# Optimization experiments

Hardware: AMD Instinct MI355X
Metric: run time of the kernel (lower is better)

The kernel has to match this reference:

```python
import math
import jax, jax.numpy as jnp
from jax import lax

D_MODEL = 1024
BATCH = 8
SEQ = 4096
DEPTH = 2

CTX_LEN = 256
GRID_W = 64
Q_BLOCK = 128
ROPE_BASE = 10000.0
EPS = 1e-6

GQA_HEADS = 8
GQA_KV_HEADS = 2
GQA_HEAD_DIM = 64
MLA_HEADS = 8
MLA_Q_RANK = 256
MLA_KV_RANK = 128
MLA_NOPE_DIM = 64
MLA_ROPE_DIM = 32
MLA_V_DIM = 64
ATTN_WIDTH = GQA_HEADS * GQA_HEAD_DIM + MLA_HEADS * MLA_V_DIM
ATTN_SPLITS = (GQA_HEADS * GQA_HEAD_DIM, GQA_KV_HEADS * GQA_HEAD_DIM, GQA_KV_HEADS * GQA_HEAD_DIM,
               MLA_Q_RANK, MLA_KV_RANK, MLA_ROPE_DIM, ATTN_WIDTH)
ATTN_IN = (GQA_HEADS + 2 * GQA_KV_HEADS) * GQA_HEAD_DIM + MLA_Q_RANK + MLA_KV_RANK + MLA_ROPE_DIM + ATTN_WIDTH
HY_WIDTH = D_MODEL
HY_ORDER = 2
HY_SHORT = 3
HY_BANDS = 16
HY_EMB = 1 + 2 * HY_BANDS
HY_FFN = 64
HY_FAST_DECAY = 0.3
HY_SLOW_DECAY = 1.5
HY_DECAY_TARGET = 1e-2


def _f32(a):
    return a.astype(jnp.float32)


def split_cols(p, sizes):
    out, start = [], 0
    for n in sizes:
        out.append(p[..., start:start + n])
        start += n
    return out


def rms_norm(x, w):
    xf = _f32(x)
    y = xf * lax.rsqrt(jnp.mean(xf * xf, axis=-1, keepdims=True) + EPS)
    return (y * _f32(w)).astype(x.dtype)


def modulate(x, norm_w, shift, scale):
    return rms_norm(x, norm_w) * (1 + scale) + shift


def axial_rope_tables(n_tokens, rot_dim):
    n_rows = n_tokens // GRID_W
    rows = jnp.repeat(jnp.arange(n_rows, dtype=jnp.int32), GRID_W)
    cols = jnp.tile(jnp.arange(GRID_W, dtype=jnp.int32), n_rows)
    quarter = rot_dim // 4
    inv_freq = ROPE_BASE ** (-jnp.arange(quarter, dtype=jnp.float32) / quarter)
    ang_r = _f32(rows)[:, None] * inv_freq
    ang_c = _f32(cols)[:, None] * inv_freq
    return (jnp.cos(ang_r), jnp.sin(ang_r), jnp.cos(ang_c), jnp.sin(ang_c))


def rotate_pairs(x, cos, sin):
    a, b = jnp.split(x, 2, axis=-1)
    return jnp.concatenate([a * cos - b * sin, b * cos + a * sin], axis=-1)


def apply_axial_rope(x, tables):
    cr, sr, cc, sc = (t[:, None, :].astype(x.dtype) for t in tables)
    xr, xc = jnp.split(x, 2, axis=-1)
    return jnp.concatenate([rotate_pairs(xr, cr, sr), rotate_pairs(xc, cc, sc)], axis=-1)


def block_attention(q, k, v, scale):
    B, Lq, Hkv, G, d = q.shape
    nb = Lq // Q_BLOCK
    kf, vf = _f32(k), _f32(v)
    qb = jnp.moveaxis(q.reshape(B, nb, Q_BLOCK, Hkv, G, d), 1, 0)

    def one_block(qi):
        s = jnp.einsum("bqhgd,bkhd->bhgqk", _f32(qi), kf) * scale
        p = jax.nn.softmax(s, axis=-1)
        return jnp.einsum("bhgqk,bkhe->bqhge", p, vf)

    o = lax.map(one_block, qb)
    return jnp.moveaxis(o, 0, 1).reshape(B, Lq, Hkv * G, v.shape[-1]).astype(v.dtype)


def attn_project(h, w_in, q_norm_w, k_norm_w, cq_norm_w, ckv_norm_w, w_uq, w_ukv, rope_a, rope_m):
    B, L, _ = h.shape
    q_a, k_a, v_a, c_q, c_kv, k_pe, gate = split_cols(h @ w_in, ATTN_SPLITS)
    q_a = rms_norm(q_a.reshape(B, L, GQA_HEADS, GQA_HEAD_DIM), q_norm_w)
    k_a = rms_norm(k_a.reshape(B, L, GQA_KV_HEADS, GQA_HEAD_DIM), k_norm_w)
    v_a = v_a.reshape(B, L, GQA_KV_HEADS, GQA_HEAD_DIM)
    q_m = (rms_norm(c_q, cq_norm_w) @ w_uq).reshape(B, L, MLA_HEADS, MLA_NOPE_DIM + MLA_ROPE_DIM)
    kv_m = (rms_norm(c_kv, ckv_norm_w) @ w_ukv).reshape(B, L, MLA_HEADS, MLA_NOPE_DIM + MLA_V_DIM)
    q_nope, q_pe = q_m[..., :MLA_NOPE_DIM], q_m[..., MLA_NOPE_DIM:]
    k_nope, v_m = kv_m[..., :MLA_NOPE_DIM], kv_m[..., MLA_NOPE_DIM:]
    k_pe = k_pe.reshape(B, L, 1, MLA_ROPE_DIM)
    if rope_a is not None:
        q_a = apply_axial_rope(q_a, rope_a)
        k_a = apply_axial_rope(k_a, rope_a)
        q_pe = apply_axial_rope(q_pe, rope_m)
        k_pe = apply_axial_rope(k_pe, rope_m)
    q_m = jnp.concatenate([q_nope, q_pe], axis=-1)
    k_m = jnp.concatenate([k_nope, jnp.broadcast_to(k_pe, (B, L, MLA_HEADS, MLA_ROPE_DIM))], axis=-1)
    return q_a, k_a, v_a, q_m, k_m, v_m, gate


def attn_mixer(h_lat, h_ctx, w_in, q_norm_w, k_norm_w, cq_norm_w, ckv_norm_w, w_uq, w_ukv, w_out, with_ctx_out):
    L = h_lat.shape[1]
    rope_a = axial_rope_tables(L, GQA_HEAD_DIM)
    rope_m = axial_rope_tables(L, MLA_ROPE_DIM)
    lq_a, lk_a, lv_a, lq_m, lk_m, lv_m, l_gate = attn_project(
        h_lat, w_in, q_norm_w, k_norm_w, cq_norm_w, ckv_norm_w, w_uq, w_ukv, rope_a, rope_m)
    cq_a, ck_a, cv_a, cq_m, ck_m, cv_m, c_gate = attn_project(
        h_ctx, w_in, q_norm_w, k_norm_w, cq_norm_w, ckv_norm_w, w_uq, w_ukv, None, None)

    def mix(q_a, q_m, gate, k_a, v_a, k_m, v_m):
        B, Lq = q_a.shape[:2]
        o_a = block_attention(q_a.reshape(B, Lq, GQA_KV_HEADS, GQA_HEADS // GQA_KV_HEADS, GQA_HEAD_DIM),
                              k_a, v_a, GQA_HEAD_DIM ** -0.5)
        o_m = block_attention(q_m[:, :, :, None, :], k_m, v_m, (MLA_NOPE_DIM + MLA_ROPE_DIM) ** -0.5)
        o = jnp.concatenate([o_a.reshape(B, Lq, -1), o_m.reshape(B, Lq, -1)], axis=-1)
        return (o * jax.nn.silu(gate)) @ w_out

    y_lat = mix(lq_a, lq_m, l_gate,
                jnp.concatenate([ck_a, lk_a], axis=1), jnp.concatenate([cv_a, lv_a], axis=1),
                jnp.concatenate([ck_m, lk_m], axis=1), jnp.concatenate([cv_m, lv_m], axis=1))
    y_ctx = mix(cq_a, cq_m, c_gate, ck_a, cv_a, ck_m, cv_m) if with_ctx_out else None
    return y_lat, y_ctx


def hyena_filters(L, w1, b1, w2, b2, w3, b3, freq):
    t = jnp.linspace(0.0, 1.0, L, dtype=jnp.float32)[:, None]
    w = (2.0 * math.pi / L) * jnp.arange(L, dtype=jnp.float32)[:, None]
    bands = jnp.linspace(1e-4, HY_BANDS - 1, HY_BANDS, dtype=jnp.float32)
    emb = jnp.concatenate([t, jnp.cos(w * bands), -jnp.sin(w * bands)], axis=-1)
    hid = jnp.sin(_f32(freq) * (emb @ _f32(w1) + _f32(b1)))
    hid = jnp.sin(_f32(freq) * (hid @ _f32(w2) + _f32(b2)))
    h = (hid @ _f32(w3) + _f32(b3)).reshape(L, HY_ORDER, 2, HY_WIDTH)
    max_decay = math.log(HY_DECAY_TARGET) / HY_FAST_DECAY
    min_decay = math.log(HY_DECAY_TARGET) / HY_SLOW_DECAY
    deltas = jnp.linspace(min_decay, max_decay, HY_WIDTH, dtype=jnp.float32)
    h = h * jnp.exp(-t * jnp.abs(deltas))[:, None, None, :]
    fwd, bwd = h[:, :, 0], h[:, :, 1]
    kern = jnp.concatenate([fwd, jnp.zeros((1, HY_ORDER, HY_WIDTH), jnp.float32), bwd[:0:-1]], axis=0)
    kern = kern / jnp.sum(jnp.abs(kern), axis=0, keepdims=True)
    return jnp.fft.rfft(kern, axis=0)


def long_conv(u, k_f, skip):
    L = u.shape[1]
    uf = _f32(u)
    y = jnp.fft.irfft(jnp.fft.rfft(uf, n=2 * L, axis=1) * k_f, n=2 * L, axis=1)[:, :L]
    return (y + uf * _f32(skip)).astype(u.dtype)


def short_conv(u, w, b):
    L = u.shape[1]
    pad = HY_SHORT // 2
    up = jnp.pad(u, ((0, 0), (pad, pad), (0, 0)))
    return sum(up[:, j:j + L] * w[j] for j in range(HY_SHORT)) + b


def hyena_mixer(h, w_in, conv_w, conv_b, f_w1, f_b1, f_w2, f_b2, f_w3, f_b3, freq, skip, w_out):
    L = h.shape[1]
    p = h @ w_in
    u = short_conv(p[..., :(HY_ORDER + 1) * HY_WIDTH], conv_w, conv_b)
    gate = p[..., (HY_ORDER + 1) * HY_WIDTH:]
    parts = jnp.split(u, HY_ORDER + 1, axis=-1)
    k_f = hyena_filters(L, f_w1, f_b1, f_w2, f_b2, f_w3, f_b3, freq)
    z = parts[0]
    for o in range(HY_ORDER):
        z = parts[o + 1] * long_conv(z, k_f[:, o], skip[o])
    return (z * jax.nn.silu(gate)) @ w_out


def setup_inputs(seed: int = 0) -> dict:
    key = jax.random.key(seed)
    ks = jax.random.split(key, 32)
    n_attn = (DEPTH + 1) // 2
    n_hy = DEPTH // 2
    f32 = jnp.float32

    def nrm(k, shape, fan_in):
        return jax.random.normal(k, shape, f32) * fan_in ** -0.5

    def gain(k, shape):
        return 1.0 + 0.05 * jax.random.normal(k, shape, f32)

    def small(k, shape, s=0.02):
        return s * jax.random.normal(k, shape, f32)

    return {
        "x": jax.random.normal(ks[0], (BATCH, SEQ, D_MODEL), f32),
        "c": jax.random.normal(ks[1], (BATCH, D_MODEL), f32),
        "ctx": jax.random.normal(ks[2], (BATCH, CTX_LEN, D_MODEL), f32),
        "c_ctx": jax.random.normal(ks[3], (D_MODEL,), f32),
        "ada_w": nrm(ks[4], (DEPTH, D_MODEL, 3 * D_MODEL), D_MODEL),
        "ada_b": small(ks[5], (DEPTH, 3 * D_MODEL)),
        "norm_w": gain(ks[6], (DEPTH, D_MODEL)),
        "attn_w_in": nrm(ks[7], (n_attn, D_MODEL, ATTN_IN), D_MODEL),
        "attn_q_norm": gain(ks[8], (n_attn, GQA_HEAD_DIM)),
        "attn_k_norm": gain(ks[9], (n_attn, GQA_HEAD_DIM)),
        "mla_q_norm": gain(ks[10], (n_attn, MLA_Q_RANK)),
        "mla_kv_norm": gain(ks[11], (n_attn, MLA_KV_RANK)),
        "mla_w_uq": nrm(ks[12], (n_attn, MLA_Q_RANK, MLA_HEADS * (MLA_NOPE_DIM + MLA_ROPE_DIM)), MLA_Q_RANK),
        "mla_w_ukv": nrm(ks[13], (n_attn, MLA_KV_RANK, MLA_HEADS * (MLA_NOPE_DIM + MLA_V_DIM)), MLA_KV_RANK),
        "attn_w_out": nrm(ks[14], (n_attn, ATTN_WIDTH, D_MODEL), ATTN_WIDTH),
        "hy_w_in": nrm(ks[15], (n_hy, D_MODEL, (HY_ORDER + 2) * HY_WIDTH), D_MODEL),
        "hy_conv_w": nrm(ks[16], (n_hy, HY_SHORT, (HY_ORDER + 1) * HY_WIDTH), HY_SHORT),
        "hy_conv_b": small(ks[17], (n_hy, (HY_ORDER + 1) * HY_WIDTH)),
        "hy_ffn_w1": nrm(ks[18], (n_hy, HY_EMB, HY_FFN), HY_EMB),
        "hy_ffn_b1": small(ks[19], (n_hy, HY_FFN), 0.1),
        "hy_ffn_w2": nrm(ks[20], (n_hy, HY_FFN, HY_FFN), HY_FFN),
        "hy_ffn_b2": small(ks[21], (n_hy, HY_FFN), 0.1),
        "hy_ffn_w3": nrm(ks[22], (n_hy, HY_FFN, HY_ORDER * 2 * HY_WIDTH), HY_FFN),
        "hy_ffn_b3": small(ks[23], (n_hy, HY_ORDER * 2 * HY_WIDTH), 0.1),
        "hy_freq": gain(ks[24], (n_hy, HY_FFN)),
        "hy_skip": small(ks[25], (n_hy, HY_ORDER, HY_WIDTH), 0.1),
        "hy_w_out": nrm(ks[26], (n_hy, HY_WIDTH, D_MODEL), HY_WIDTH),
        "final_norm_w": gain(ks[27], (D_MODEL,)),
    }


def reference(x, c, ctx, c_ctx, ada_w, ada_b, norm_w, attn_w_in, attn_q_norm, attn_k_norm,
              mla_q_norm, mla_kv_norm, mla_w_uq, mla_w_ukv, attn_w_out, hy_w_in, hy_conv_w, hy_conv_b,
              hy_ffn_w1, hy_ffn_b1, hy_ffn_w2, hy_ffn_b2, hy_ffn_w3, hy_ffn_b3, hy_freq, hy_skip,
              hy_w_out, final_norm_w):
    last_attn = (DEPTH - 1) - ((DEPTH - 1) % 2)
    s_lat = jax.nn.silu(c)
# ... rest of the reference not shown
```

## Files before the change

### kernel.hip

```cpp
#include <hip/hip_runtime.h>
#include <hip/hip_cooperative_groups.h>
#include <cstdio>
#include <cstdint>
namespace cg = cooperative_groups;

#ifndef MK_LAUNCHES
#define MK_LAUNCHES 1
#endif

#ifndef PROBE_REPEAT
#define PROBE_REPEAT -1
#endif
#ifndef DBG_SKIP
#define DBG_SKIP 0
#endif
#define DEV __device__ __forceinline__
typedef unsigned short bf16_t;
typedef short bf16x8 __attribute__((ext_vector_type(8)));
typedef short s16x4 __attribute__((ext_vector_type(4)));
typedef float f32x16 __attribute__((ext_vector_type(16)));
typedef float f32x4 __attribute__((ext_vector_type(4)));
typedef float f32x2 __attribute__((ext_vector_type(2)));
typedef unsigned u32x4 __attribute__((ext_vector_type(4)));
typedef unsigned u32x2 __attribute__((ext_vector_type(2)));
// ... 849 lines not shown
        }
        float mx = p0[0];
#pragma unroll
        for (int r = 1; r < 16; ++r) mx = fmaxf(mx, p0[r]);
#pragma unroll
        for (int r = 0; r < 16; ++r) mx = fmaxf(mx, p1[r]);
        mx = fmaxf(mx, __shfl_xor(mx, 32));
        const float m_new = fmaxf(m_run, mx);
        const float alpha = __builtin_amdgcn_exp2f(m_run - m_new);
        m_run = m_new;
        float ls = 0.f;
#pragma unroll
        for (int r = 0; r < 16; ++r) { p0[r] = __builtin_amdgcn_exp2f(p0[r] - m_new); p1[r] = __builtin_amdgcn_exp2f(p1[r] - m_new); ls += p0[r] + p1[r]; }
        l_run = l_run * alpha + ls;
#pragma unroll
        for (int r = 0; r < 16; ++r) { o0[r] *= alpha; o1[r] *= alpha; }
        u32x4 pw[4];
        pw[0] = (u32x4){pk2(p0[0], p0[1]), pk2(p0[2], p0[3]), pk2(p0[4], p0[5]), pk2(p0[6], p0[7])};
        pw[1] = (u32x4){pk2(p0[8], p0[9]), pk2(p0[10], p0[11]), pk2(p0[12], p0[13]), pk2(p0[14], p0[15])};
        pw[2] = (u32x4){pk2(p1[0], p1[1]), pk2(p1[2], p1[3]), pk2(p1[4], p1[5]), pk2(p1[6], p1[7])};
        pw[3] = (u32x4){pk2(p1[8], p1[9]), pk2(p1[10], p1[11]), pk2(p1[12], p1[13]), pk2(p1[14], p1[15])};
#pragma unroll
        for (int s = 0; s < 4; ++s) {
            const bf16x8 pb = __builtin_bit_cast(bf16x8, pw[s]);
#pragma unroll
            for (int dt = 0; dt < 2; ++dt) {
                const char* vp = b_ + vt_off + s * 16 * VRS + dt * 64;
                const s16x4 lo = __builtin_bit_cast(s16x4, __builtin_amdgcn_ds_read_tr16_b64_v4i16((LAS s16x4*)vp));
                const s16x4 hh = __builtin_bit_cast(s16x4, __builtin_amdgcn_ds_read_tr16_b64_v4i16((LAS s16x4*)(vp + 8 * VRS)));
                const bf16x8 vf = (bf16x8){lo[0], lo[1], lo[2], lo[3], hh[0], hh[1], hh[2], hh[3]};
                if (dt == 0) o0 = __builtin_amdgcn_mfma_f32_32x32x16_bf16(vf, pb, o0, 0, 0, 0);
                else o1 = __builtin_amdgcn_mfma_f32_32x32x16_bf16(vf, pb, o1, 0, 0, 0);
            }
        }
        if (more) A_STORE((t + 1) & 1);
        __syncthreads();
    }
#undef A_LOAD
#undef A_STORE
    const float lt = l_run + __shfl_xor(l_run, 32); const float inv = 1.0f / lt;
    const size_t tok = (size_t)(b * SEQ + q0 + wid * 32 + l31);
#pragma unroll
    for (int dt = 0; dt < 2; ++dt)
#pragma unroll
        for (int g = 0; g < 4; ++g) { const int d = 32 * dt + 8 * g + 4 * hi; const size_t off = tok * 1024 + ocol + d;
            const u32x2 gw = *(const u32x2*)(Gt + off);
            const f32x16& oo = dt ? o1 : o0;
            u32x2 w; w.x = pk2(oo[4 * g] * inv * lo_bf(gw.x), oo[4 * g + 1] * inv * hi_bf(gw.x)); w.y = pk2(oo[4 * g + 2] * inv * lo_bf(gw.y), oo[4 * g + 3] * inv * hi_bf(gw.y));
            *(u32x2*)(OG + off) = w; }
}

DEV float max3f_s(float a, float b, float c) { float r; asm("v_max3_f32 %0, %1, %2, %3" : "=v"(r) : "v"(a), "v"(b), "v"(c)); return r; }
DEV float max2f_s(float a, float b) { float r; asm("v_max_f32_e32 %0, %1, %2" : "=v"(r) : "v"(a), "v"(b)); return r; }
DEV float fadd_s(float a, float b) { float r; asm("v_add_f32_e32 %0, %1, %2" : "=v"(r) : "v"(a), "v"(b)); return r; }
DEV float sum8_after_trans(float a, float b, float c, float d, float e, float f, float g, float h) {
    float r, t;
    asm("s_nop 0\n\tv_add_f32_e32 %0, %2, %3\n\tv_add_f32_e32 %1, %4, %5\n\tv_add_f32_e32 %0, %0, %6\n\tv_add_f32_e32 %1, %1, %7\n\tv_add_f32_e32 %0, %0, %8\n\tv_add_f32_e32 %1, %1, %9\n\tv_add_f32_e32 %0, %0, %1"
        : "=&v"(r), "=&v"(t) : "v"(a), "v"(b), "v"(c), "v"(d), "v"(e), "v"(f), "v"(g), "v"(h));
    return r;
}
DEV float swapmax32(float v) { auto rr = __builtin_amdgcn_permlane32_swap(__float_as_uint(v), __float_as_uint(v), false, false); return fmaxf(__uint_as_float(rr[0]), __uint_as_float(rr[1])); }
DEV float swapsum32(float v) { auto rr = __builtin_amdgcn_permlane32_swap(__float_as_uint(v), __float_as_uint(v), false, false); return __uint_as_float(rr[0]) + __uint_as_float(rr[1]); }
template <int DQK>
DEV void attn_unit2(char* lds, const bf16_t* __restrict__ Q, int ldq, int qcol, const bf16_t* __restrict__ Kp, int ldk, int kcol, const bf16_t* __restrict__ Vp, int ldv, int vcol,
                    const bf16_t* __restrict__ Gt, bf16_t* OG, int ocol, int b, int q0) {
    constexpr int KRS = (DQK + 8) * 2, KB = 64 * KRS, VRS = 192, VB = 64 * VRS, NKS = DQK / 16, KCH = DQK / 8, VOFF = 2 * KB;
    constexpr float THR = 8.0f;
    constexpr int NT = LK / 64;
    const int tid = TID(), lane = tid & 63, wid = tid >> 6, l31 = lane & 31, hi = lane >> 5;
    bf16x8 qf[NKS];
    { const bf16_t* qp = Q + (size_t)(b * SEQ + q0 + wid * 32 + l31) * ldq + qcol + hi * 8;
#pragma unroll
        for (int ks = 0; ks < NKS; ++ks) qf[ks] = *(const bf16x8*)(qp + ks * 16); }
    const bf16_t* kbase = Kp + (size_t)b * LK * ldk + kcol; const bf16_t* vbase = Vp + (size_t)b * LK * ldv + vcol;
    constexpr bool K2 = (KCH * 64 > 512);
    const bool k2 = K2 && (tid + 512 < KCH * 64);
    const int kr0 = tid / KCH, kc0 = tid % KCH, kr1 = k2 ? (tid + 512) / KCH : kr0, kc1 = k2 ? (tid + 512) % KCH : kc0;
    const int vr = tid >> 3, vc = tid & 7;
    u32x4 skX0, skX1 = {0u, 0u, 0u, 0u}, svX;
#define A_LOADK(t, S) do { const int tt_ = (t) < NT ? (t) : NT - 1; const size_t kp_ = (size_t)tt_ * 64; sk##S##0 = *(const u32x4*)(kbase + (kp_ + kr0) * ldk + kc0 * 8); if (K2) sk##S##1 = *(const u32x4*)(kbase + (kp_ + kr1) * ldk + kc1 * 8); } while (0)
#define A_LOADV(t, S) do { const int tt_ = (t) < NT ? (t) : NT - 1; sv##S = *(const u32x4*)(vbase + ((size_t)tt_ * 64 + vr) * ldv + vc * 8); } while (0)
#define A_STOREK(slot, S) do { char* b_ = lds + (slot) * KB; *(u32x4*)(b_ + kr0 * KRS + kc0 * 16) = sk##S##0; if (K2) *(u32x4*)(b_ + kr1 * KRS + kc1 * 16) = sk##S##1; } while (0)
#define A_STOREV(slot, S) do { *(u32x4*)(lds + VOFF + (slot) * VB + vr * VRS + vc * 16) = sv##S; } while (0)
    f32x16 o0, o1, negm;
#pragma unroll
    for (int r = 0; r < 16; ++r) { o0[r] = 0.f; o1[r] = 0.f; negm[r] = 0.f; }
    asm volatile("" : "+v"(negm));
    float mhat = 0.f, l_run = 0.f;
    const int g1 = (lane >> 4) & 1, tq = (lane & 15) >> 2, tp = lane & 3;
    const int vt_off = VOFF + (4 * hi + tq) * VRS + (16 * g1 + 4 * tp) * 2;
    const int kf_off = l31 * KRS + hi * 16;
#define A_QK(P0, P1, slot) do { const char* kb_ = lds + (slot) * KB + kf_off; \
        _Pragma("unroll") for (int ks = 0; ks < NKS; ++ks) { \
            const bf16x8 ka = *(const bf16x8*)(kb_ + ks * 32); const bf16x8 kb2 = *(const bf16x8*)(kb_ + 32 * KRS + ks * 32); \
            if (ks == 0) { P0 = __builtin_amdgcn_mfma_f32_32x32x16_bf16(ka, qf[0], negm, 0, 0, 0); P1 = __builtin_amdgcn_mfma_f32_32x32x16_bf16(kb2, qf[0], negm, 0, 0, 0); } \
            else { P0 = __builtin_amdgcn_mfma_f32_32x32x16_bf16(ka, qf[ks], P0, 0, 0, 0); P1 = __builtin_amdgcn_mfma_f32_32x32x16_bf16(kb2, qf[ks], P1, 0, 0, 0); } } } while (0)
    A_LOADK(0, X); A_LOADV(0, X); A_STOREK(0, X); A_STOREV(0, X); A_LOADK(1, X); A_STOREK(1, X);
    __syncthreads();
    f32x16 pA0, pA1, pB0, pB1;
#pragma unroll
    for (int r = 0; r < 16; ++r) { pB0[r] = 0.f; pB1[r] = 0.f; }
    A_QK(pA0, pA1, 0);
#define A_STEP(P0, P1, N0, N1, t, SL, SS) do { \
        A_LOADK((t) + 2, SL); A_LOADV((t) + 1, SL); \
        __builtin_amdgcn_s_setprio(1); A_QK(N0, N1, ((t) + 1) & 1); __builtin_amdgcn_s_setprio(0); \
        float a_ = fmaxf(fmaxf(P0[0], P0[1]), P1[0]), c_ = fmaxf(fmaxf(P0[2], P0[3]), P1[1]); a_ = fmaxf(fmaxf(a_, P1[2]), P1[3]); \
        _Pragma("unroll") for (int r = 4; r < 16; r += 4) { a_ = fmaxf(fmaxf(a_, P0[r]), P0[r + 1]); c_ = fmaxf(fmaxf(c_, P0[r + 2]), P0[r + 3]); a_ = fmaxf(fmaxf(a_, P1[r]), P1[r + 1]); c_ = fmaxf(fmaxf(c_, P1[r + 2]), P1[r + 3]); } \
        const float rm = swapmax32(fmaxf(a_, c_)); \
        if ((t) == 0 || __any(rm > THR)) { \
            const float dl = ((t) == 0) ? rm : fmaxf(rm, 0.f); mhat += dl; \
            _Pragma("unroll") for (int r = 0; r < 16; ++r) { P0[r] -= dl; P1[r] -= dl; N0[r] -= dl; N1[r] -= dl; } \
            if ((t) != 0) { const float f = __builtin_amdgcn_exp2f(-dl); l_run *= f; _Pragma("unroll") for (int r = 0; r < 16; ++r) { o0[r] *= f; o1[r] *= f; } } \
            _Pragma("unroll") for (int r = 0; r < 16; ++r) negm[r] = -mhat; asm volatile("" : "+v"(negm)); } \
        _Pragma("unroll") for (int r = 0; r < 16; ++r) { P0[r] = __builtin_amdgcn_exp2f(P0[r]); P1[r] = __builtin_amdgcn_exp2f(P1[r]); } \
        { const float q0_ = sum8_after_trans(P0[0], P0[1], P0[2], P0[3], P0[4], P0[5], P0[6], P0[7]), q1_ = sum8_after_trans(P0[8], P0[9], P0[10], P0[11], P0[12], P0[13], P0[14], P0[15]); \
          const float q2_ = sum8_after_trans(P1[0], P1[1], P1[2], P1[3], P1[4], P1[5], P1[6], P1[7]), q3_ = sum8_after_trans(P1[8], P1[9], P1[10], P1[11], P1[12], P1[13], P1[14], P1[15]); \
          l_run += (q0_ + q1_) + (q2_ + q3_); } \
        u32x4 pw[4]; \
        pw[0] = (u32x4){pk2(P0[0], P0[1]), pk2(P0[2], P0[3]), pk2(P0[4], P0[5]), pk2(P0[6], P0[7])}; \
        pw[1] = (u32x4){pk2(P0[8], P0[9]), pk2(P0[10], P0[11]), pk2(P0[12], P0[13]), pk2(P0[14], P0[15])}; \
        pw[2] = (u32x4){pk2(P1[0], P1[1]), pk2(P1[2], P1[3]), pk2(P1[4], P1[5]), pk2(P1[6], P1[7])}; \
        pw[3] = (u32x4){pk2(P1[8], P1[9]), pk2(P1[10], P1[11]), pk2(P1[12], P1[13]), pk2(P1[14], P1[15])}; \
        { const char* vb_ = lds + ((t) & 1) * VB + vt_off; \
        _Pragma("unroll") for (int s = 0; s < 4; ++s) { const bf16x8 pb = __builtin_bit_cast(bf16x8, pw[s]); \
            _Pragma("unroll") for (int dt = 0; dt < 2; ++dt) { const char* vp = vb_ + s * 16 * VRS + dt * 64; \
                const s16x4 lo = __builtin_bit_cast(s16x4, __builtin_amdgcn_ds_read_tr16_b64_v4i16((LAS s16x4*)vp)); \
                const s16x4 hh = __builtin_bit_cast(s16x4, __builtin_amdgcn_ds_read_tr16_b64_v4i16((LAS s16x4*)(vp + 8 * VRS))); \
                const bf16x8 vf = (bf16x8){lo[0], lo[1], lo[2], lo[3], hh[0], hh[1], hh[2], hh[3]}; \
                if (dt == 0) o0 = __builtin_amdgcn_mfma_f32_32x32x16_bf16(vf, pb, o0, 0, 0, 0); else o1 = __builtin_amdgcn_mfma_f32_32x32x16_bf16(vf, pb, o1, 0, 0, 0); } } } \
        A_STOREK((t) & 1, SS); A_STOREV(((t) + 1) & 1, SS); \
        __syncthreads(); } while (0)
    for (int t = 0; t < NT; t += 2) {
        A_STEP(pA0, pA1, pB0, pB1, t, X, X);
        A_STEP(pB0, pB1, pA0, pA1, t + 1, X, X);
    }
#undef A_STEP
#undef A_QK
#undef A_LOADK
#undef A_LOADV
#undef A_STOREK
#undef A_STOREV
    const float inv = 1.0f / swapsum32(l_run);
    const size_t tok = (size_t)(b * SEQ + q0 + wid * 32 + l31);
#pragma unroll
    for (int dt = 0; dt < 2; ++dt)
#pragma unroll
        for (int g = 0; g < 4; ++g) { const int d = 32 * dt + 8 * g + 4 * hi; const size_t off = tok * 1024 + ocol + d;
            const u32x2 gw = *(const u32x2*)(Gt + off);
            const f32x16& oo = dt ? o1 : o0;
            u32x2 w; w.x = pk2(oo[4 * g] * inv * lo_bf(gw.x), oo[4 * g + 1] * inv * hi_bf(gw.x)); w.y = pk2(oo[4 * g + 2] * inv * lo_bf(gw.y), oo[4 * g + 3] * inv * hi_bf(gw.y));
            *(u32x2*)(OG + off) = w; }
}

DEV void phase_attn(char* lds, const Params& p) {
    const bf16_t* QA = (const bf16_t*)(p.ws + WS_QA); const bf16_t* KA = (const bf16_t*)(p.ws + WS_KA); const bf16_t* VA = (const bf16_t*)(p.ws + WS_VA);
    const bf16_t* QM = (const bf16_t*)(p.ws + WS_QM); const bf16_t* KM = (const bf16_t*)(p.ws + WS2_KM); const bf16_t* VM = (const bf16_t*)(p.ws + WS2_VM);
    const bf16_t* G = (const bf16_t*)(p.ws + WS_G); bf16_t* OG = (bf16_t*)(p.ws + WS2_OG);
    const int vblk = (gridDim.x % 8 == 0) ? (int)((blockIdx.x % 8) * (gridDim.x / 8) + blockIdx.x / 8) : (int)blockIdx.x;
    for (int u = vblk; u < 2048; u += gridDim.x) {
        const int type = u >> 10, rem = u & 1023, b = rem >> 7, h = (rem >> 4) & 7, qb = rem & 15;
        if (type == 0) attn_unit2<64>(lds, QA, 512, h * 64, KA, 128, (h >> 2) * 64, VA, 128, (h >> 2) * 64, G, OG, h * 64, b, qb * 256);
        else attn_unit2<96>(lds, QM, 768, h * 96, KM, 768, h * 96, VM, 512, h * 64, G, OG, 512 + h * 64, b, qb * 256);
    }
}

constexpr int CV_PADL = 192, CV_ROW = 4488, CV_RS = CV_ROW * 2;
constexpr int CV_UB = 8 * CV_RS;
constexpr int CV_FS = 16416;
DEV void conv_load_filter(char* lds, const bf16_t* gr) {
    const int tid = TID();
#pragma unroll
    for (int rnd = 0; rnd < 2; ++rnd) {
        const int ch = tid + rnd * 512;
        const u32x4 a = *(const u32x4*)(gr + ch * 8);
        u32x4 bq = {0u, 0u, 0u, 0u}; if (ch + 1 < 1024) bq = *(const u32x4*)(gr + ch * 8 + 8);
        const unsigned w[8] = {a.x, a.y, a.z, a.w, bq.x, bq.y, bq.z, bq.w};
        char* f = lds + CV_UB + ch * 16;
        *(u32x4*)(f) = a;
        u32x4 c1, c2, c3;
        c1.x = __builtin_amdgcn_alignbit(w[1], w[0], 16); c1.y = __builtin_amdgcn_alignbit(w[2], w[1], 16); c1.z = __builtin_amdgcn_alignbit(w[3], w[2], 16); c1.w = __builtin_amdgcn_alignbit(w[4], w[3], 16);
        c2 = (u32x4){w[1], w[2], w[3], w[4]};
        c3.x = __builtin_amdgcn_alignbit(w[2], w[1], 16); c3.y = __builtin_amdgcn_alignbit(w[3], w[2], 16); c3.z = __builtin_amdgcn_alignbit(w[4], w[3], 16); c3.w = __builtin_amdgcn_alignbit(w[5], w[4], 16);
        *(u32x4*)(f + CV_FS) = c1; *(u32x4*)(f + 2 * CV_FS) = c2; *(u32x4*)(f + 3 * CV_FS) = c3;
    }
}
DEV void sconv4(const bf16_t* px, int t, float w0, float w1, float w2, float bias, float* u) {
    const u32x2 mid = *(const u32x2*)(px + t);
    const float pm = (t > 0) ? bf2f(px[t - 1]) : 0.f, pp = (t + 4 < SEQ) ? bf2f(px[t + 4]) : 0.f;
    const float q0 = lo_bf(mid.x), q1 = hi_bf(mid.x), q2 = lo_bf(mid.y), q3 = hi_bf(mid.y);
    u[0] = w0 * pm + w1 * q0 + w2 * q1 + bias; u[1] = w0 * q0 + w1 * q1 + w2 * q2 + bias; u[2] = w0 * q1 + w1 * q2 + w2 * q3 + bias; u[3] = w0 * q2 + w1 * q3 + w2 * pp + bias;
}
template <bool V0, bool V1>
DEV void conv_step(const char* lds, f32x16 (&acc)[2][2], const int (&a_off)[2], const int (&b_off)[2], int d) {
    bf16x8 fa[2][4];
#pragma unroll
    for (int mt = 0; mt < 2; ++mt)
#pragma unroll
        for (int ks = 0; ks < 4; ++ks) { const char* ap = lds + a_off[mt] - 128 * d + ks * 32;
            const u32x2 lo = *(const u32x2*)ap, hh = *(const u32x2*)(ap + 8);
            fa[mt][ks] = __builtin_bit_cast(bf16x8, (u32x4){lo.x, lo.y, hh.x, hh.y}); }
#pragma unroll
    for (int n = 0; n < 2; ++n) {
        if ((n == 0 && V0) || (n == 1 && V1)) {
#pragma unroll
            for (int ks = 0; ks < 4; ++ks) { const bf16x8 fb = *(const bf16x8*)(lds + b_off[n] - 128 * d + ks * 32);
#pragma unroll
                for (int mt = 0; mt < 2; ++mt) acc[n][mt] = __builtin_amdgcn_mfma_f32_32x32x16_bf16(fa[mt][ks], fb, acc[n][mt], 0, 0, 0); }
        }
    }
}
struct ConvFrags { bf16x8 a[6], b0[4], b1[4]; };
DEV void conv_load_frags(ConvFrags& F, const char* lds, int a_off0, int a_off0h, int b_off0, int b_off1, int d) {
#pragma unroll
    for (int j = 0; j < 6; ++j) { const u32x2 lo = *(const u32x2*)(lds + a_off0 - 128 * d + (j - 2) * 32), hh = *(const u32x2*)(lds + a_off0h - 128 * d + (j - 2) * 32);
        F.a[j] = __builtin_bit_cast(bf16x8, (u32x4){lo.x, lo.y, hh.x, hh.y}); }
#pragma unroll
    for (int ks = 0; ks < 4; ++ks) { F.b0[ks] = *(const bf16x8*)(lds + b_off0 - 128 * d + ks * 32); F.b1[ks] = *(const bf16x8*)(lds + b_off1 - 128 * d + ks * 32); }
}
DEV void conv_mfma_frags(const ConvFrags& F, f32x16 (&acc)[2][2]) {
#pragma unroll
    for (int ks = 0; ks < 4; ++ks) {
        acc[0][0] = __builtin_amdgcn_mfma_f32_32x32x16_bf16(F.a[ks + 2], F.b0[ks], acc[0][0], 0, 0, 0);
        acc[0][1] = __builtin_amdgcn_mfma_f32_32x32x16_bf16(F.a[ks], F.b0[ks], acc[0][1], 0, 0, 0);
        acc[1][0] = __builtin_amdgcn_mfma_f32_32x32x16_bf16(F.a[ks + 2], F.b1[ks], acc[1][0], 0, 0, 0);
        acc[1][1] = __builtin_amdgcn_mfma_f32_32x32x16_bf16(F.a[ks], F.b1[ks], acc[1][1], 0, 0, 0);
    }
}
DEV void conv_mfma_loop(const char* lds, f32x16 (&acc)[2][2], int wid, int lane) {
    const int l31 = lane & 31, hi = lane >> 5;
#pragma unroll
    for (int a = 0; a < 2; ++a)
#pragma unroll
        for (int b = 0; b < 2; ++b)
#pragma unroll
            for (int r = 0; r < 16; ++r) acc[a][b][r] = 0.f;
    int a_off[2];
#pragma unroll
    for (int mt = 0; mt < 2; ++mt) { const int r = l31 + 32 * mt, q = (4 - (r & 3)) & 3; a_off[mt] = CV_UB + q * CV_FS + (4096 - r - q + 8 * hi) * 2; }
    int b_off[2];
#pragma unroll
    for (int n = 0; n < 2; ++n) { const int nt = 2 * wid + n; b_off[n] = (l31 & 7) * CV_RS + (CV_PADL + 64 * (4 * nt + (l31 >> 3)) + 8 * hi) * 2; }
    const int dlo = 8 * wid - 63;
#pragma unroll
    for (int j = 0; j < 4; ++j) conv_step<true, false>(lds, acc, a_off, b_off, dlo + j);
    ConvFrags F0, F1; const int d0 = dlo + 4; int a_hi = a_off[0] + 8; asm volatile("" : "+v"(a_hi));
    conv_load_frags(F0, lds, a_off[0], a_hi, b_off[0], b_off[1], d0);
#pragma unroll 1
    for (int j = 0; j < 31; ++j) { const int d = d0 + 2 * j;
        conv_load_frags(F1, lds, a_off[0], a_hi, b_off[0], b_off[1], d + 1); __builtin_amdgcn_sched_barrier(0);
        conv_mfma_frags(F0, acc); __builtin_amdgcn_sched_barrier(0);
        conv_load_frags(F0, lds, a_off[0], a_hi, b_off[0], b_off[1], d + 2); __builtin_amdgcn_sched_barrier(0);
        conv_mfma_frags(F1, acc); __builtin_amdgcn_sched_barrier(0); }
    conv_mfma_frags(F0, acc);
#pragma unroll
    for (int j = 0; j < 4; ++j) conv_step<false, true>(lds, acc, a_off, b_off, dlo + 67 + j);
}
DEV void conv_unit(char* lds, const Params& p, int c) {
    const int tid = TID(), lane = tid & 63, wid = tid >> 6, l31 = lane & 31, hi = lane >> 5;
    const bf16_t* PT = (const bf16_t*)(p.ws + WS_PT); const bf16_t* GR = (const bf16_t*)(p.ws + WS_GR); const float* ssum = (const float*)(p.ws + WS_SSUM);
    bf16_t* OG2 = (bf16_t*)(p.ws + WS_OG2);
    for (int i = tid; i < 8 * 98; i += 512) { const int b = i / 98, j = i % 98;
        const int e = (j < 48) ? j * 4 : (CV_PADL + SEQ + (j - 48) * 4); *(u32x2*)(lds + b * CV_RS + e * 2) = (u32x2){0u, 0u}; }
    { const float w0 = p.conv_w[c], w1 = p.conv_w[3072 + c], w2 = p.conv_w[6144 + c], bias = p.conv_b[c];
        for (int i = tid; i < 8 * 1024; i += 512) { const int b = i >> 10, t = (i & 1023) * 4; float u[4];
            sconv4(PT + ((size_t)(b * 4096 + c)) * 4096, t, w0, w1, w2, bias, u);
            u32x2 w; w.x = pk2(u[0], u[1]); w.y = pk2(u[2], u[3]); *(u32x2*)(lds + b * CV_RS + (CV_PADL + t) * 2) = w; } }
    conv_load_filter(lds, GR + (size_t)c * 8192);
    __syncthreads();
    f32x16 acc[2][2];
    conv_mfma_loop(lds, acc, wid, lane);
    __syncthreads();
    { const float invs = 1.0f / ssum[c], sk = p.skip[c];
        const float w0 = p.conv_w[1024 + c], w1 = p.conv_w[3072 + 1024 + c], w2 = p.conv_w[6144 + 1024 + c], bias = p.conv_b[1024 + c];
        const int b = l31 & 7;
#pragma unroll
        for (int n = 0; n < 2; ++n) { const int i = 4 * (2 * wid + n) + (l31 >> 3);
#pragma unroll
            for (int mt = 0; mt < 2; ++mt)
#pragma unroll
                for (int g = 0; g < 4; ++g) { const int t = 64 * i + 32 * mt + 8 * g + 4 * hi; float x1[4];
                    sconv4(PT + ((size_t)(b * 4096 + 1024 + c)) * 4096, t, w0, w1, w2, bias, x1);
                    char* up = lds + b * CV_RS + (CV_PADL + t) * 2; const u32x2 vw = *(const u32x2*)up;
                    const float z0 = x1[0] * (acc[n][mt][4 * g] * invs + sk * lo_bf(vw.x)), z1 = x1[1] * (acc[n][mt][4 * g + 1] * invs + sk * hi_bf(vw.x));
                    const float z2 = x1[2] * (acc[n][mt][4 * g + 2] * invs + sk * lo_bf(vw.y)), z3 = x1[3] * (acc[n][mt][4 * g + 3] * invs + sk * hi_bf(vw.y));
                    u32x2 w; w.x = pk2(z0, z1); w.y = pk2(z2, z3); *(u32x2*)up = w; } } }
    conv_load_filter(lds, GR + (size_t)(1024 + c) * 8192);
    __syncthreads();
    conv_mfma_loop(lds, acc, wid, lane);
    { const float invs = 1.0f / ssum[1024 + c], sk = p.skip[1024 + c];
        const float w0 = p.conv_w[2048 + c], w1 = p.conv_w[3072 + 2048 + c], w2 = p.conv_w[6144 + 2048 + c], bias = p.conv_b[2048 + c];
        const int b = l31 & 7;
#pragma unroll
        for (int n = 0; n < 2; ++n) { const int i = 4 * (2 * wid + n) + (l31 >> 3);
#pragma unroll
            for (int mt = 0; mt < 2; ++mt)
#pragma unroll
                for (int g = 0; g < 4; ++g) { const int t = 64 * i + 32 * mt + 8 * g + 4 * hi; float x2[4];
                    sconv4(PT + ((size_t)(b * 4096 + 2048 + c)) * 4096, t, w0, w1, w2, bias, x2);
                    const u32x2 zw = *(const u32x2*)(lds + b * CV_RS + (CV_PADL + t) * 2);
                    const u32x2 gw = *(const u32x2*)(PT + ((size_t)(b * 4096 + 3072 + c)) * 4096 + t);
                    const float y0 = x2[0] * (acc[n][mt][4 * g] * invs + sk * lo_bf(zw.x)) * silu(lo_bf(gw.x)), y1 = x2[1] * (acc[n][mt][4 * g + 1] * invs + sk * hi_bf(zw.x)) * silu(hi_bf(gw.x));
                    const float y2 = x2[2] * (acc[n][mt][4 * g + 2] * invs + sk * lo_bf(zw.y)) * silu(lo_bf(gw.y)), y3 = x2[3] * (acc[n][mt][4 * g + 3] * invs + sk * hi_bf(zw.y)) * silu(hi_bf(gw.y));
                    u32x2 w; w.x = pk2(y0, y1); w.y = pk2(y2, y3); *(u32x2*)(OG2 + ((size_t)(b * 1024 + c)) * 4096 + t) = w; } } }
    __syncthreads();
}

struct Raw3 { u32x2 mid; unsigned halo; };
DEV Raw3 ld_raw3(const bf16_t* px, int t) {
    Raw3 r; r.mid = *(const u32x2*)(px + t);
    const unsigned a = px[t - 1], b = px[t + 4];
    r.halo = (t > 0 ? a : 0u) | ((t + 4 < SEQ ? b : 0u) << 16);
    return r;
}
DEV void sconv_raw(const Raw3& r, float w0, float w1, float w2, float bias, float* u) {
// ... 436 lines not shown
```

Measured before the change: 2.178 ms.

## Add software-pipelined GQA attention unit with lazy softmax rescaling

Adds a new attention inner loop for the GQA heads. It triple-buffers K and V tiles through direct global-to-LDS DMA and interleaves the QK MFMAs, exp2, and PV MFMAs across two score buffers. The running max is only bumped when the row max exceeds a threshold, which skips most output rescales, and the output is written through an LDS staging area for coalesced gated stores. The aim is to hide memory latency and cut softmax overhead, at the cost of heavy hand-scheduled inline asm that must stay correct. Only the GQA heads use the new path; the MLA heads keep the old unit.

```diff
diff --git a/kernel.hip b/kernel.hip
--- a/kernel.hip
+++ b/kernel.hip
@@ -1025,6 +1025,209 @@
             *(u32x2*)(OG + off) = w; }
 }
 
+namespace at3 {
+typedef LAS const char* lds_cptr;
+constexpr int SLOTV = 8192;
+DEV void glds16(const void* gsrc, unsigned lds_dst) { unsigned keep;
+    asm volatile("s_mov_b32 %0, m0\n\ts_mov_b32 m0, %2\n\ts_nop 0\n\tglobal_load_lds_dwordx4 %1, off\n\ts_mov_b32 m0, %0" : "=&s"(keep) : "v"(gsrc), "s"(lds_dst) : "memory"); }
+DEV float fsub_s(float a, float b) { float r; asm("v_sub_f32_e32 %0, %1, %2" : "=v"(r) : "v"(a), "v"(b)); return r; }
+DEV s16x4 vtr(lds_cptr p) { return __builtin_bit_cast(s16x4, __builtin_amdgcn_ds_read_tr16_b64_v4i16((LAS s16x4*)p)); }
+DEV void kload2(bf16x8* kf, lds_cptr kp, int j) { kf[2 * j] = *(const LAS bf16x8*)(kp + j * 2048); kf[2 * j + 1] = *(const LAS bf16x8*)(kp + j * 2048 + 512); }
+DEV float rowmax(const f32x16& p0, const f32x16& p1) {
+    float a = max3f_s(p0[0], p0[1], p1[0]), b = max3f_s(p0[2], p0[3], p1[1]); a = max3f_s(a, p1[2], p1[3]);
+#pragma unroll
+    for (int r = 4; r < 16; r += 4) { a = max3f_s(a, p0[r], p0[r + 1]); b = max3f_s(b, p0[r + 2], p0[r + 3]); a = max3f_s(a, p1[r], p1[r + 1]); b = max3f_s(b, p1[r + 2], p1[r + 3]); }
+    const float m = max2f_s(a, b);
+    auto rr = __builtin_amdgcn_permlane32_swap(__float_as_uint(m), __float_as_uint(m), false, false);
+    return max2f_s(__uint_as_float(rr[0]), __uint_as_float(rr[1]));
+}
+DEV void pv(f32x16* o, int vb, bf16x8 pa0, bf16x8 pa1, bf16x8 pa2, bf16x8 pa3) {
+#pragma unroll
+    for (int d0 = 0; d0 < 2; ++d0) { s16x4 lo[4], hi[4];
+#pragma unroll
+        for (int ks = 0; ks < 4; ++ks) {
+            asm volatile("ds_read_b64_tr_b16 %0,%1 offset:%c2" : "=&v"(lo[ks]) : "v"(vb), "i"(d0 * 4096 + ks * 1024) : "memory");
+            asm volatile("ds_read_b64_tr_b16 %0,%1 offset:%c2" : "=&v"(hi[ks]) : "v"(vb), "i"(d0 * 4096 + ks * 1024 + 512) : "memory"); }
+        asm volatile("s_waitcnt lgkmcnt(0)" ::: "memory"); __builtin_amdgcn_sched_barrier(0);
+#define AT_PK(k) (bf16x8){lo[k][0], lo[k][1], lo[k][2], lo[k][3], hi[k][0], hi[k][1], hi[k][2], hi[k][3]}
+        o[d0] = __builtin_amdgcn_mfma_f32_32x32x16_bf16(pa0, AT_PK(0), o[d0], 0, 0, 0);
+        o[d0] = __builtin_amdgcn_mfma_f32_32x32x16_bf16(pa1, AT_PK(1), o[d0], 0, 0, 0);
+        o[d0] = __builtin_amdgcn_mfma_f32_32x32x16_bf16(pa2, AT_PK(2), o[d0], 0, 0, 0);
+        o[d0] = __builtin_amdgcn_mfma_f32_32x32x16_bf16(pa3, AT_PK(3), o[d0], 0, 0, 0);
+#undef AT_PK
+    }
+}
+#define AT_SBAR() __builtin_amdgcn_sched_barrier(0)
+#define AT_WAIT_BAR(N) asm volatile("s_waitcnt vmcnt(%c0) lgkmcnt(0)\n\ts_barrier" :: "i"(N) : "memory")
+#define AT_MFMA(a, b, c) __builtin_amdgcn_mfma_f32_32x32x16_bf16(a, b, c, 0, 0, 0)
+
+template <int DQK>
+DEV void attn_unit3(char* shm, const bf16_t* __restrict__ Q, int ldq, int qcol, const bf16_t* __restrict__ Kp, int ldk, int kcol, const bf16_t* __restrict__ Vp, int ldv, int vcol,
+                    const bf16_t* __restrict__ Gt, bf16_t* OG, int ocol, int b, int q0) {
+    constexpr int NKS = DQK / 16, KD = (DQK > 64) ? 2 : 1, SLOTK = DQK * 128;
+    constexpr int L_K = 0, L_V = 3 * SLOTK, L_WS = L_V + 3 * SLOTV, L_OST = L_WS + 8 * 256;
+    constexpr int NT = LK / 64;
+    constexpr float THRL = 8.0f;
+    const int tid = TID(), lane = tid & 63, r32 = lane & 31, hi = lane >> 5; const int wid = __builtin_amdgcn_readfirstlane(tid >> 6);
+    const bf16_t* Qw = Q + (size_t)(b * SEQ + q0 + wid * 32) * ldq + qcol;
+    const bf16_t* Kh = Kp + (size_t)b * LK * ldk + kcol; const bf16_t* Vh = Vp + (size_t)b * LK * ldv + vcol;
+    const unsigned lds0 = (unsigned)(uintptr_t)shm;
+    float* wsf = (float*)(shm + L_WS) + wid * 64;
+    const bf16_t* ksrc = Kh + (size_t)lane * ldk + wid * 8;
+    const int k2el = (8 + (wid & 3) - wid) * 8;
+    const bf16_t* vsrc = Vh + (size_t)(16 * (wid & 3) + (lane >> 2)) * ldv + (wid >> 2) * 32 + (lane & 3) * 8;
+    const unsigned kdst = lds0 + L_K + wid * 1024, kdst2 = lds0 + L_K + (8 + (wid & 3)) * 1024, vdst = lds0 + L_V + wid * 1024;
+#define KOFF(sl) ((DQK == 64) ? (sl) : ((sl) + ((sl) >> 1)))
+#define DMA_K(t, sl) do { const bf16_t* s_ = ksrc + (size_t)(t) * 64 * ldk; glds16(s_, (unsigned)__builtin_amdgcn_readfirstlane(kdst + KOFF(sl))); \
+        if (KD == 2) glds16(s_ + k2el, (unsigned)__builtin_amdgcn_readfirstlane(kdst2 + KOFF(sl))); } while (0)
+#define DMA_V(t, sl) glds16(vsrc + (size_t)(t) * 64 * ldv, (unsigned)__builtin_amdgcn_readfirstlane(vdst + (sl)))
+    const int vb0 = (int)(lds0 + L_V) + ((lane >> 4) & 1) * 32 + (lane & 3) * 8 + (4 * hi + ((lane & 15) >> 2)) * 64;
+    bf16x8 kf[2 * NKS];
+    const lds_cptr shm3 = (lds_cptr)shm; const lds_cptr kp0 = shm3 + L_K + hi * 1024 + r32 * 16;
+    const lds_cptr vp0 = shm3 + L_V + ((lane >> 4) & 1) * 32 + (lane & 3) * 8 + (4 * hi + ((lane & 15) >> 2)) * 64;
+    DMA_K(0, 0); DMA_V(0, 0); DMA_K(1, SLOTV);
+    bf16x8 qr[NKS];
+#pragma unroll
+    for (int d0 = 0; d0 < NKS; ++d0) qr[d0] = *(const bf16x8*)(Qw + (size_t)r32 * ldq + d0 * 16 + hi * 8);
+    float mhat = 0.f, l_reg = 0.f; f32x16 o[2]; o[0] = f32x16{}; o[1] = f32x16{}; f32x16 negm = f32x16{}; asm volatile("" : "+v"(negm));
+    bool resc = false;
+#define RESC() do { if (resc) { asm volatile("s_waitcnt lgkmcnt(0)" ::: "memory"); \
+        _Pragma("unroll") for (int d_ = 0; d_ < 2; ++d_) _Pragma("unroll") for (int r = 0; r < 16; ++r) o[d_][r] *= wsf[crow(r, hi)]; } } while (0)
+    f32x16 pA0, pA1, pB0, pB1;
+    int sl_prev = 0, sl_cur = 0, sl_next = SLOTV;
+#define ROT() do { sl_prev = sl_cur; sl_cur = sl_next; sl_next = (sl_next == 2 * SLOTV) ? 0 : sl_next + SLOTV; } while (0)
+    DMA_K(2, 2 * SLOTV);
+    AT_WAIT_BAR(1 + 2 * KD);
+    {
+#pragma unroll
+        for (int d0 = 0; d0 < NKS; ++d0) {
+            const bf16x8 b0 = *(const LAS bf16x8*)(kp0 + d0 * 2048); const bf16x8 b1 = *(const LAS bf16x8*)(kp0 + d0 * 2048 + 512);
+            if (d0 == 0) { pA0 = AT_MFMA(b0, qr[0], negm); pA1 = AT_MFMA(b1, qr[0], negm); } else { pA0 = AT_MFMA(b0, qr[d0], pA0); pA1 = AT_MFMA(b1, qr[d0], pA1); } }
+        asm volatile("s_nop 15\n\ts_nop 7" : "+v"(pA0), "+v"(pA1));
+        const float rm = rowmax(pA0, pA1);
+        mhat = fadd_s(mhat, rm);
+#pragma unroll
+        for (int r = 0; r < 16; ++r) { pA0[r] = fsub_s(pA0[r], rm); pA1[r] = fsub_s(pA1[r], rm); }
+#pragma unroll
+        for (int r = 0; r < 16; ++r) negm[r] = -mhat;
+        asm volatile("" : "+v"(negm));
+#pragma unroll
+        for (int r = 0; r < 16; ++r) pA0[r] = __builtin_amdgcn_exp2f(pA0[r]);
+#pragma unroll
+        for (int r = 0; r < 16; ++r) pA1[r] = __builtin_amdgcn_exp2f(pA1[r]);
+    }
+    AT_WAIT_BAR(0);
+    DMA_K(3, 0); DMA_V(1, SLOTV);
+    ROT();
+#pragma unroll
+    for (int j = 0; j < NKS; ++j) kload2(kf, kp0 + KOFF(sl_cur), j);
+    AT_WAIT_BAR(KD + 1);
+    s16x4 vlo[8], vhi[8]; u32x4 pw0, pw1, pw2, pw3;
+#define PKW(P, B) pk2(P[B], P[B + 1])
+#define PAF(k) __builtin_bit_cast(bf16x8, pw##k)
+#define VFR(i) (bf16x8){vlo[i][0], vlo[i][1], vlo[i][2], vlo[i][3], vhi[i][0], vhi[i][1], vhi[i][2], vhi[i][3]}
+#define PIN(x) asm volatile("" : "+v"(x))
+#define MX3(a, b, c) __builtin_fmaxf(__builtin_fmaxf((a), (b)), (c))
+#define GAPA(MF, A0, A1, A2, A3, W0, W1, PW) do { MF; sacc += A0; sacc += A1; sacc += A2; sacc += A3; PIN(sacc); W0; W1; PIN(PW); AT_SBAR(); } while (0)
+#define EX(v) __builtin_amdgcn_exp2f(v)
+#define GAPB(MF, X, B) do { MF; X[B] = EX(X[B]); X[B + 1] = EX(X[B + 1]); X[B + 2] = EX(X[B + 2]); X[B + 3] = EX(X[B + 3]); PIN(X); AT_SBAR(); } while (0)
+#define VRD(i) do { vlo[i] = vtr(vp_ + (((i) >> 2) * 4096 + ((i) & 3) * 1024)); vhi[i] = vtr(vp_ + (((i) >> 2) * 4096 + ((i) & 3) * 1024 + 512)); } while (0)
+#define KRD(G, j) do { if (G) { kload2(kf, kp0 + KOFF(sl_next), j); AT_SBAR(); } } while (0)
+#define STEP(C0, C1, P0, P1, t, GK, GV, GL) do { AT_SBAR(); \
+    const lds_cptr vp_ = vp0 + sl_prev; \
+    VRD(0); AT_SBAR(); float sacc = (P0[0] + P0[1]); \
+    GAPA(C0 = AT_MFMA(kf[0], qr[0], negm), P0[2], P0[3], P0[4], P0[5], pw0[0] = PKW(P0, 0), pw0[1] = PKW(P0, 2), pw0); \
+    VRD(4); AT_SBAR(); GAPA(C1 = AT_MFMA(kf[1], qr[0], negm), P0[6], P0[7], P0[8], P0[9], pw0[2] = PKW(P0, 4), pw0[3] = PKW(P0, 6), pw0); \
+    VRD(1); AT_SBAR(); GAPA(C0 = AT_MFMA(kf[2], qr[1], C0), P0[10], P0[11], P0[12], P0[13], pw1[0] = PKW(P0, 8), pw1[1] = PKW(P0, 10), pw1); \
+    VRD(5); AT_SBAR(); GAPA(C1 = AT_MFMA(kf[3], qr[1], C1), P0[14], P0[15], P1[0], P1[1], pw1[2] = PKW(P0, 12), pw1[3] = PKW(P0, 14), pw1); \
+    VRD(2); AT_SBAR(); GAPA(C0 = AT_MFMA(kf[4], qr[2], C0), P1[2], P1[3], P1[4], P1[5], pw2[0] = PKW(P1, 0), pw2[1] = PKW(P1, 2), pw2); \
+    VRD(6); AT_SBAR(); GAPA(C1 = AT_MFMA(kf[5], qr[2], C1), P1[6], P1[7], P1[8], P1[9], pw2[2] = PKW(P1, 4), pw2[3] = PKW(P1, 6), pw2); \
+    VRD(3); AT_SBAR(); GAPA(C0 = AT_MFMA(kf[6], qr[3], C0), P1[10], P1[11], P1[12], P1[13], pw3[0] = PKW(P1, 8), pw3[1] = PKW(P1, 10), pw3); \
+    VRD(7); AT_SBAR(); GAPA(C1 = AT_MFMA(kf[7], qr[3], C1), P1[14], P1[15], 0.f, 0.f, pw3[2] = PKW(P1, 12), pw3[3] = PKW(P1, 14), pw3); \
+    if (NKS == 6) { C0 = AT_MFMA(kf[8 % (2 * NKS)], qr[4 % NKS], C0); AT_SBAR(); C1 = AT_MFMA(kf[9 % (2 * NKS)], qr[4 % NKS], C1); AT_SBAR(); \
+                    C0 = AT_MFMA(kf[10 % (2 * NKS)], qr[5 % NKS], C0); AT_SBAR(); C1 = AT_MFMA(kf[11 % (2 * NKS)], qr[5 % NKS], C1); AT_SBAR(); } \
+    l_reg += sacc; \
+    if (GK) { DMA_K((t) + 3, sl_cur); } if (GV) { DMA_V((t) + 1, sl_next); } \
+    { float a = MX3(C0[0], C0[1], C1[0]), b_ = MX3(C0[2], C0[3], C1[1]); a = MX3(a, C1[2], C1[3]); \
+      _Pragma("unroll") for (int r = 4; r < 16; r += 4) { a = MX3(a, C0[r], C0[r + 1]); b_ = MX3(b_, C0[r + 2], C0[r + 3]); a = MX3(a, C1[r], C1[r + 1]); b_ = MX3(b_, C1[r + 2], C1[r + 3]); } \
+      float rm = __builtin_fmaxf(a, b_); { auto rr = __builtin_amdgcn_permlane32_swap(__float_as_uint(rm), __float_as_uint(rm), false, false); rm = __builtin_fmaxf(__uint_as_float(rr[0]), __uint_as_float(rr[1])); } \
+      resc = false; \
+      if (__builtin_expect(__any(rm > THRL), 0)) { const float dl = __builtin_fmaxf(rm, 0.f); mhat += dl; \
+        _Pragma("unroll") for (int r = 0; r < 16; ++r) { C0[r] -= dl; C1[r] -= dl; } \
+        _Pragma("unroll") for (int r = 0; r < 16; ++r) negm[r] = -mhat; asm volatile("" : "+v"(negm)); \
+        const float f = __builtin_amdgcn_exp2f(-dl); l_reg *= f; if (hi == 0) wsf[r32] = f; resc = true; } } \
+    AT_SBAR(); \
+    GAPB(o[0] = AT_MFMA(PAF(0), VFR(0), o[0]), C0, 0); \
+    GAPB(o[1] = AT_MFMA(PAF(0), VFR(4), o[1]), C0, 4); \
+    KRD(GL, 0); GAPB(o[0] = AT_MFMA(PAF(1), VFR(1), o[0]), C0, 8); \
+    KRD(GL, 1); GAPB(o[1] = AT_MFMA(PAF(1), VFR(5), o[1]), C0, 12); \
+    KRD(GL, 2); GAPB(o[0] = AT_MFMA(PAF(2), VFR(2), o[0]), C1, 0); \
+    KRD(GL, 3); GAPB(o[1] = AT_MFMA(PAF(2), VFR(6), o[1]), C1, 4); \
+    if (NKS == 6) KRD(GL, 4 % NKS); GAPB(o[0] = AT_MFMA(PAF(3), VFR(3), o[0]), C1, 8); \
+    if (NKS == 6) KRD(GL, 5 % NKS); GAPB(o[1] = AT_MFMA(PAF(3), VFR(7), o[1]), C1, 12); \
+    } while (0)
+    int t = 1;
+    for (; t + 5 < NT; t += 2) {
+        STEP(pB0, pB1, pA0, pA1, t, true, true, true);     AT_WAIT_BAR(KD + 1); RESC(); ROT();
+        STEP(pA0, pA1, pB0, pB1, t + 1, true, true, true); AT_WAIT_BAR(KD + 1); RESC(); ROT();
+    }
+#define ENDW(tt) do { if ((tt) + 3 < NT) { AT_WAIT_BAR(KD + 1); } else if ((tt) + 2 < NT) { AT_WAIT_BAR(1); } else { AT_WAIT_BAR(0); } } while (0)
+    for (; t + 1 < NT; t += 2) {
+        STEP(pB0, pB1, pA0, pA1, t, (t + 3 < NT), (t + 1 < NT), (t + 1 < NT));         ENDW(t);     RESC(); ROT();
+        STEP(pA0, pA1, pB0, pB1, t + 1, (t + 4 < NT), (t + 2 < NT), (t + 2 < NT));     ENDW(t + 1); RESC(); ROT();
+    }
+    STEP(pB0, pB1, pA0, pA1, NT - 1, false, false, false); RESC();
+    { float sacc = pB0[0] + pB0[1];
+#pragma unroll
+      for (int r = 2; r < 16; ++r) sacc += pB0[r];
+#pragma unroll
+      for (int r = 0; r < 16; ++r) sacc += pB1[r];
+      l_reg += sacc;
+      pw0 = (u32x4){PKW(pB0, 0), PKW(pB0, 2), PKW(pB0, 4), PKW(pB0, 6)}; pw1 = (u32x4){PKW(pB0, 8), PKW(pB0, 10), PKW(pB0, 12), PKW(pB0, 14)};
+      pw2 = (u32x4){PKW(pB1, 0), PKW(pB1, 2), PKW(pB1, 4), PKW(pB1, 6)}; pw3 = (u32x4){PKW(pB1, 8), PKW(pB1, 10), PKW(pB1, 12), PKW(pB1, 14)};
+      AT_SBAR(); pv(o, vb0 + sl_cur, PAF(0), PAF(1), PAF(2), PAF(3)); }
+#undef PKW
+#undef PAF
+#undef VFR
+#undef PIN
+#undef MX3
+#undef GAPA
+#undef GAPB
+#undef EX
+#undef VRD
+#undef KRD
+#undef STEP
+#undef ENDW
+    { auto rr = __builtin_amdgcn_permlane32_swap(__float_as_uint(l_reg), __float_as_uint(l_reg), false, false); l_reg = __uint_as_float(rr[0]) + __uint_as_float(rr[1]); }
+    if (hi == 0) wsf[32 + r32] = l_reg; asm volatile("s_waitcnt lgkmcnt(0)" ::: "memory");
+    float rli[16];
+#pragma unroll
+    for (int r = 0; r < 16; ++r) rli[r] = __builtin_amdgcn_rcpf(wsf[32 + crow(r, hi)]);
+    { bf16_t* stg = (bf16_t*)(shm + L_OST) + wid * 2048;
+#pragma unroll
+      for (int r = 0; r < 16; ++r) { const int orow = crow(r, hi);
+#pragma unroll
+          for (int d0 = 0; d0 < 2; ++d0) stg[orow * 64 + d0 * 32 + r32] = f2bf(o[d0][r] * rli[r]); }
+      asm volatile("s_waitcnt lgkmcnt(0)" ::: "memory");
+      const size_t tok0 = (size_t)(b * SEQ + q0 + wid * 32);
+#pragma unroll
+      for (int i = 0; i < 4; ++i) { const int row = i * 8 + (lane >> 3), ch = lane & 7; const u32x4 v = *(const u32x4*)(stg + row * 64 + ch * 8);
+          const size_t off = (tok0 + row) * 1024 + ocol + ch * 8; const u32x4 g = *(const u32x4*)(Gt + off);
+          u32x4 w; w.x = pk2(lo_bf(v.x) * lo_bf(g.x), hi_bf(v.x) * hi_bf(g.x)); w.y = pk2(lo_bf(v.y) * lo_bf(g.y), hi_bf(v.y) * hi_bf(g.y));
+          w.z = pk2(lo_bf(v.z) * lo_bf(g.z), hi_bf(v.z) * hi_bf(g.z)); w.w = pk2(lo_bf(v.w) * lo_bf(g.w), hi_bf(v.w) * hi_bf(g.w));
+          *(u32x4*)(OG + off) = w; } }
+    asm volatile("s_waitcnt vmcnt(0) lgkmcnt(0)\n\ts_barrier" ::: "memory");
+#undef DMA_K
+#undef DMA_V
+#undef KOFF
+#undef RESC
+#undef ROT
+}
+#undef AT_SBAR
+#undef AT_WAIT_BAR
+#undef AT_MFMA
+}
+
 DEV void phase_attn(char* lds, const Params& p) {
     const bf16_t* QA = (const bf16_t*)(p.ws + WS_QA); const bf16_t* KA = (const bf16_t*)(p.ws + WS_KA); const bf16_t* VA = (const bf16_t*)(p.ws + WS_VA);
     const bf16_t* QM = (const bf16_t*)(p.ws + WS_QM); const bf16_t* KM = (const bf16_t*)(p.ws + WS2_KM); const bf16_t* VM = (const bf16_t*)(p.ws + WS2_VM);
@@ -1032,7 +1235,7 @@
     const int vblk = (gridDim.x % 8 == 0) ? (int)((blockIdx.x % 8) * (gridDim.x / 8) + blockIdx.x / 8) : (int)blockIdx.x;
     for (int u = vblk; u < 2048; u += gridDim.x) {
         const int type = u >> 10, rem = u & 1023, b = rem >> 7, h = (rem >> 4) & 7, qb = rem & 15;
-        if (type == 0) attn_unit2<64>(lds, QA, 512, h * 64, KA, 128, (h >> 2) * 64, VA, 128, (h >> 2) * 64, G, OG, h * 64, b, qb * 256);
+        if (type == 0) at3::attn_unit3<64>(lds, QA, 512, h * 64, KA, 128, (h >> 2) * 64, VA, 128, (h >> 2) * 64, G, OG, h * 64, b, qb * 256);
         else attn_unit2<96>(lds, QM, 768, h * 96, KM, 768, h * 96, VM, 512, h * 64, G, OG, 512 + h * 64, b, qb * 256);
     }
 }
```

Result: faster. 2.133 ms (-2.0%).
